# Performance work log

Hardware: AMD Instinct MI355X
Metric: run time of the kernel (lower is better)

The kernel has to match this reference:

```python
"""Hybrid interleaved decoder trunk: short gated convolution layers alternating with
LongNet-style dilated sliding-window attention layers, each followed by a dense SwiGLU FFN.

Inputs:
  x            (BATCH, SEQ, D_MODEL)           residual stream
  mix_norm     (DEPTH, D_MODEL)                RMSNorm gain before each token mixer
  ffn_norm     (DEPTH, D_MODEL)                RMSNorm gain before each FFN
  final_norm   (D_MODEL,)                      final RMSNorm gain
  conv_w_in    (N_CONV, D_MODEL, 3*D_MODEL)    combined projection -> [B gate | C gate | value]
  conv_kernel  (N_CONV, CONV_WIDTH, D_MODEL)   depthwise causal conv taps
  conv_w_out   (N_CONV, D_MODEL, D_MODEL)
  attn_w_qkv   (N_ATTN, D_MODEL, 3*D_MODEL)    single combined q/k/v projection (16 heads x 64)
  attn_w_out   (N_ATTN, D_MODEL, D_MODEL)
  rel_bias     (NUM_BUCKETS, N_HEADS)          T5 relative-position bias, shared by all layers
  ffn_w_gate   (DEPTH, D_MODEL, D_FF)
  ffn_w_up     (DEPTH, D_MODEL, D_FF)
  ffn_w_down   (DEPTH, D_FF, D_MODEL)
Output: (BATCH, SEQ, D_MODEL)
Layer i uses mixer (i mod 2): 0 -> short gated conv, 1 -> dilated attention.
"""
import math
import jax, jax.numpy as jnp
from jax import lax

D_MODEL = 1024
BATCH = 8
SEQ = 2048
DEPTH = 4

N_MIXERS = 2
N_HEADS = 16
HEAD_DIM = D_MODEL // N_HEADS
CONV_WIDTH = 3
BRANCHES = ((128, 1), (512, 4), (2048, 16))
NUM_BUCKETS = 32
MAX_DISTANCE = 2048
D_FF = ((8 * D_MODEL // 3 + 255) // 256) * 256
EPS = 1e-6
NEG_INF = -1e30


def rms_norm(x, g):
    xf = x.astype(jnp.float32)
    y = xf * lax.rsqrt(jnp.mean(xf * xf, axis=-1, keepdims=True) + EPS)
    return (y * g.astype(jnp.float32)).astype(x.dtype)


def t5_bucket(dist):
    """Causal T5 bucketing of non-negative distances into NUM_BUCKETS log-spaced buckets."""
    exact = NUM_BUCKETS // 2
    df = jnp.maximum(dist, 1).astype(jnp.float32)
    large = exact + (jnp.log(df / exact) / math.log(MAX_DISTANCE / exact)
                     * (NUM_BUCKETS - exact)).astype(jnp.int32)
    large = jnp.minimum(large, NUM_BUCKETS - 1)
    return jnp.where(dist < exact, dist, large)


def short_conv_mixer(h, w_in, conv_k, w_out):
    b, c, u = jnp.split(h @ w_in, 3, axis=-1)
    y = lax.conv_general_dilated(
        c * u, conv_k[:, None, :].astype(u.dtype),
        window_strides=(1,), padding=[(CONV_WIDTH - 1, 0)],
        dimension_numbers=("NWC", "WIO", "NWC"),
        feature_group_count=D_MODEL)
    return (b * y) @ w_out


def dilated_branch(q, k, v, rel_bias, window, dilation):
    """Query t attends to keys t - j*dilation, j = 0..window//dilation (causal).
    Keys are gathered by stride: positions are regrouped by residue mod dilation, which
    turns the pattern into a banded causal window over each strided subsequence.
    Returns normalised output (B,S,H,Dh) and log-denominator (B,S,H) in float32."""
    bsz, seq, nh, dh = q.shape
    blk = window // dilation
    L = seq // dilation
    nb = -(-L // blk)
    Lp = nb * blk

    def sub(t):
        t = t.reshape(bsz, L, dilation, nh, dh).transpose(0, 2, 1, 3, 4)
        t = jnp.pad(t, ((0, 0), (0, 0), (0, Lp - L), (0, 0), (0, 0)))
        return t.reshape(bsz, dilation, nb, blk, nh, dh)

    def with_prev(t):
        prev = jnp.pad(t, ((0, 0), (0, 0), (1, 0), (0, 0), (0, 0), (0, 0)))[:, :, :-1]
        return jnp.concatenate([prev, t], axis=3)

    qb = sub(q)
    kk = with_prev(sub(k))
    vv = with_prev(sub(v))

    s = jnp.einsum("brnqhd,brnkhd->brnhqk", qb, kk,
                   preferred_element_type=jnp.float32) * (HEAD_DIM ** -0.5)
    qi = jnp.arange(blk)[:, None]
    ki = jnp.arange(2 * blk)[None, :]
    rel = qi + blk - ki
    band = (rel >= 0) & (rel <= blk)
    valid_start = (jnp.arange(nb)[:, None, None] > 0) | (ki >= blk)[None]
    mask = band[None] & valid_start
    bias = rel_bias[t5_bucket(jnp.clip(rel, 0) * dilation)]
    s = s + bias.transpose(2, 0, 1).astype(jnp.float32)
    s = jnp.where(mask[:, None], s, NEG_INF)
    lse = jax.nn.logsumexp(s, axis=-1)
    p = jnp.exp(s - lse[..., None])
    o = jnp.einsum("brnhqk,brnkhd->brnqhd", p.astype(v.dtype), vv,
                   preferred_element_type=jnp.float32)

    o = o.reshape(bsz, dilation, Lp, nh, dh)[:, :, :L]
    o = o.transpose(0, 2, 1, 3, 4).reshape(bsz, seq, nh, dh)
    lse = lse.transpose(0, 1, 2, 4, 3).reshape(bsz, dilation, Lp, nh)[:, :, :L]
    lse = lse.transpose(0, 2, 1, 3).reshape(bsz, seq, nh)
    return o, lse


def dilated_attention_mixer(h, w_qkv, w_out, rel_bias):
    bsz, seq, _ = h.shape
    qkv = (h @ w_qkv).reshape(bsz, seq, 3, N_HEADS, HEAD_DIM)
    q, k, v = qkv[:, :, 0], qkv[:, :, 1], qkv[:, :, 2]
    outs, lses = [], []
    for window, dilation in BRANCHES:
        o, l = dilated_branch(q, k, v, rel_bias, window, dilation)
        outs.append(o)
        lses.append(l)
    alpha = jax.nn.softmax(jnp.stack(lses, axis=0), axis=0)
    o = jnp.sum(alpha[..., None] * jnp.stack(outs, axis=0), axis=0)
    return o.reshape(bsz, seq, D_MODEL).astype(h.dtype) @ w_out


def swiglu(h, w_gate, w_up, w_down):
    return (jax.nn.silu(h @ w_gate) * (h @ w_up)) @ w_down


def setup_inputs(seed: int = 0) -> dict:
    key = jax.random.key(seed)
    ks = jax.random.split(key, 14)
    n_conv = (DEPTH + 1) // 2
    n_attn = DEPTH // 2
    f32 = jnp.float32
    nrm = lambda k, shape, scale: jax.random.normal(k, shape, f32) * scale
    return {
        "x": nrm(ks[0], (BATCH, SEQ, D_MODEL), 1.0),
        "mix_norm": 1.0 + nrm(ks[1], (DEPTH, D_MODEL), 0.05),
        "ffn_norm": 1.0 + nrm(ks[2], (DEPTH, D_MODEL), 0.05),
        "final_norm": 1.0 + nrm(ks[3], (D_MODEL,), 0.05),
        "conv_w_in": nrm(ks[4], (n_conv, D_MODEL, 3 * D_MODEL), D_MODEL ** -0.5),
        "conv_kernel": nrm(ks[5], (n_conv, CONV_WIDTH, D_MODEL), CONV_WIDTH ** -0.5),
        "conv_w_out": nrm(ks[6], (n_conv, D_MODEL, D_MODEL), D_MODEL ** -0.5),
        "attn_w_qkv": nrm(ks[7], (n_attn, D_MODEL, 3 * D_MODEL), D_MODEL ** -0.5),
        "attn_w_out": nrm(ks[8], (n_attn, D_MODEL, D_MODEL), D_MODEL ** -0.5),
        "rel_bias": nrm(ks[9], (NUM_BUCKETS, N_HEADS), 0.2),
        "ffn_w_gate": nrm(ks[10], (DEPTH, D_MODEL, D_FF), D_MODEL ** -0.5),
        "ffn_w_up": nrm(ks[11], (DEPTH, D_MODEL, D_FF), D_MODEL ** -0.5),
        "ffn_w_down": nrm(ks[12], (DEPTH, D_FF, D_MODEL), D_FF ** -0.5),
    }


def reference(x, mix_norm, ffn_norm, final_norm, conv_w_in, conv_kernel, conv_w_out,
              attn_w_qkv, attn_w_out, rel_bias, ffn_w_gate, ffn_w_up, ffn_w_down):
    for i in range(DEPTH):
        h = rms_norm(x, mix_norm[i])
        j = i // N_MIXERS
        if i % N_MIXERS == 0:
            x = x + short_conv_mixer(h, conv_w_in[j], conv_kernel[j], conv_w_out[j])
        else:
            x = x + dilated_attention_mixer(h, attn_w_qkv[j], attn_w_out[j], rel_bias)
        h = rms_norm(x, ffn_norm[i])
        x = x + swiglu(h, ffn_w_gate[i], ffn_w_up[i], ffn_w_down[i])
    return rms_norm(x, final_norm)
```

## Files before the change

kernel.hip:

```cpp
#include <hip/hip_runtime.h>
#include <cstdio>
#include <cstdint>
namespace pg8 {
#define PG8_LAS __attribute__((address_space(3)))
typedef unsigned short bf16_t;
typedef short bf16x8 __attribute__((ext_vector_type(8)));
typedef float f32x4 __attribute__((ext_vector_type(4)));
typedef unsigned u32x4 __attribute__((ext_vector_type(4)));
constexpr int BM = 256, BK = 64, HALF = 128, HTB = HALF * BK * 2  , STAGE_BYTES = 8 * HTB, NXCD = 8, WGM = 4;

__host__ __device__ __forceinline__ int lds_byte(int r, int c) { const int st = (r >> 4) * 2 + (c >> 5), rr = r & 15, cc = c & 31, ob = rr * 64 + cc * 2; return st * 1024 + (ob ^ (((ob >> 9) & 1) << 5)); }
__host__ __device__ __forceinline__ void stage_rc(int b, int& R, int& C) { const int st = b / 1024, sb = b % 1024, swz = sb ^ (((sb >> 9) & 1) << 5); R = (st >> 1) * 16 + swz / 64; C = (st & 1) * 32 + (swz % 64) / 2; }
__host__ __device__ __forceinline__ int perm32(int rho) { const int n = rho >> 4, i = rho & 15; return 8 * (i >> 2) + 4 * n + (i & 3); }

struct Unit { int pm, pn, ord; };
struct Gemm { const bf16_t* A; const bf16_t* Bt; int M, N, K; };

struct StaticOrder {
    int nM, nN, nwg, G, c;
    __host__ __device__ void init(int M, int N, int G_, int c_) { nM = M / BM; nN = N / BM; nwg = nM * nN; G = G_; c = c_; }
    __host__ __device__ bool next(int i, Unit& u) const {
        const long L = (long)i * G + c; if (L >= nwg) return false;
        int wgid = (int)L; { const int q = nwg / NXCD, r = nwg % NXCD, xcd = wgid % NXCD, off = wgid / NXCD; wgid = (xcd < r ? xcd * (q + 1) : r * (q + 1) + (xcd - r) * q) + off; }
        const int nig = WGM * nN, gid = wgid / nig, fm = gid * WGM, gsz = (nM - fm) < WGM ? (nM - fm) : WGM;
        u.pm = fm + ((wgid % nig) % gsz); u.pn = (wgid % nig) / gsz; u.ord = i; return true;
    }
    __device__ __forceinline__ void a_ready(const Unit&) const {}
    __device__ __forceinline__ void done(const Unit&) const {}
    __device__ __forceinline__ void after_first_stage() const {}
};

constexpr int MROWS = 16384;
#ifndef USE_F16
#define USE_F16 0
#endif
typedef _Float16 h16x2 __attribute__((ext_vector_type(2))); typedef _Float16 h16x8 __attribute__((ext_vector_type(8))); typedef float f32x2c __attribute__((ext_vector_type(2)));
#if USE_F16
__device__ __forceinline__ unsigned cvt_pk_bf16(float lo, float hi) { const f32x2c v = {lo, hi}; return __builtin_bit_cast(unsigned, __builtin_convertvector(v, h16x2)); }
#define PG8_MFMA16(a, b, c) __builtin_amdgcn_mfma_f32_16x16x32_f16(__builtin_bit_cast(pg8::h16x8, (a)), __builtin_bit_cast(pg8::h16x8, (b)), (c), 0, 0, 0)
#else
typedef __bf16 bf16x2c __attribute__((ext_vector_type(2)));
__device__ __forceinline__ unsigned cvt_pk_bf16(float lo, float hi) { const f32x2c v = {lo, hi}; return __builtin_bit_cast(unsigned, __builtin_convertvector(v, bf16x2c)); }
#define PG8_MFMA16(a, b, c) __builtin_amdgcn_mfma_f32_16x16x32_bf16((a), (b), (c), 0, 0, 0)
#endif
__device__ __forceinline__ u32x4 pack8(const f32x4 v0, const f32x4 v1) { u32x4 w; w.x = cvt_pk_bf16(v0[0], v0[1]); w.y = cvt_pk_bf16(v0[2], v0[3]); w.z = cvt_pk_bf16(v1[0], v1[1]); w.w = cvt_pk_bf16(v1[2], v1[3]); return w; }
__device__ __forceinline__ float row_rstd(const float* ssq, int row) {
    const float s = (ssq[row] + ssq[MROWS + row]) + (ssq[2 * MROWS + row] + ssq[3 * MROWS + row]);
    return __builtin_amdgcn_rsqf(s * (1.0f / 1024.0f) + 1e-6f);
}
#define XPOSE_SETUP(stg_, wr_, wc_, fr_, fq_) const int xp_lane = (fq_) * 16 + (fr_), xp_tr = xp_lane >> 2, xp_tc = xp_lane & 3; PG8_LAS unsigned char* const xp_sl = (stg_) + ((wr_) * 4 + (wc_)) * 2048; \
    const int xp_wo = (fr_) * 64 + (((fq_) ^ ((fr_) >> 2)) << 4), xp_ro = xp_tr * 64 + ((xp_tc ^ (xp_tr >> 2)) << 4)
__device__ __forceinline__ u32x4 xpose_turn(PG8_LAS unsigned char* slot, int wo, int ro, const u32x4 v) { *(PG8_LAS u32x4*)(slot + wo) = v; return *(const PG8_LAS u32x4*)(slot + ro); }
#define XPOSE_TURN(slot_, v_) xpose_turn(xp_sl + (slot_) * 1024, xp_wo, xp_ro, (v_))
struct EpiQKV {
// ... 2 lines not shown
    __device__ __forceinline__ void operator()(const f32x4 (&acc)[2][2][4][2], const Unit& u, int wr, int wc, int fr, int fq) const {
        XPOSE_SETUP(stg, wr, wc, fr, fq);
        const int row0 = u.pm * BM + wr * 64 + xp_tr, col0 = u.pn * BM + wc * 32 + 8 * xp_tc;
        const float sc = (u.pn < 4) ? c2 : 1.0f;
#pragma unroll
        for (int ai = 0; ai < 2; ++ai)
#pragma unroll
            for (int m = 0; m < 4; ++m) { const int row = row0 + ai * HALF + m * 16; const float rs = this->rs[u.ord * BM + ai * HALF + wr * 64 + m * 16 + fr] * sc; bf16_t* rowp = O + (size_t)row * 3072 + col0;
#pragma unroll
                for (int bj = 0; bj < 2; ++bj) *(u32x4*)(rowp + bj * HALF) = XPOSE_TURN(bj, pack8(acc[ai][bj][m][0] * rs, acc[ai][bj][m][1] * rs)); }
    }
};
struct EpiConvIn {
    static constexpr bool PERM = true, AFTER_DRAIN = false;
    bf16_t* Bo; bf16_t* CU; const PG8_LAS float* rs; PG8_LAS unsigned char* stg;
    __device__ __forceinline__ void operator()(const f32x4 (&acc)[2][2][4][2], const Unit& u, int wr, int wc, int fr, int fq) const {
        XPOSE_SETUP(stg, wr, wc, fr, fq);
        const int row0 = u.pm * BM + wr * 64 + xp_tr;
        if (u.pn < 4) {
            const int col0 = u.pn * BM + wc * 32 + 8 * xp_tc;
#pragma unroll
            for (int ai = 0; ai < 2; ++ai)
#pragma unroll
                for (int m = 0; m < 4; ++m) { const int row = row0 + ai * HALF + m * 16; const float rs = this->rs[u.ord * BM + ai * HALF + wr * 64 + m * 16 + fr]; bf16_t* rowp = Bo + (size_t)row * 1024 + col0;
#pragma unroll
                    for (int bj = 0; bj < 2; ++bj) *(u32x4*)(rowp + bj * HALF) = XPOSE_TURN(bj, pack8(acc[ai][bj][m][0] * rs, acc[ai][bj][m][1] * rs)); }
        } else {
            const int col0 = (u.pn - 4) * HALF + wc * 32 + 8 * xp_tc;
#pragma unroll
            for (int ai = 0; ai < 2; ++ai)
#pragma unroll
                for (int m = 0; m < 4; ++m) { const int row = row0 + ai * HALF + m * 16; const float rs = this->rs[u.ord * BM + ai * HALF + wr * 64 + m * 16 + fr]; const float rs2 = rs * rs;
                    *(u32x4*)(CU + (size_t)row * 1024 + col0) = XPOSE_TURN(m & 1, pack8(acc[ai][0][m][0] * acc[ai][1][m][0] * rs2, acc[ai][0][m][1] * acc[ai][1][m][1] * rs2)); }
        }
    }
};
__device__ __forceinline__ f32x4 swiglu4(const f32x4 g, const f32x4 u, float rs) {
    const f32x4 gk = g * (rs * -1.4426950408889634f);
    f32x4 t; t[0] = __builtin_amdgcn_exp2f(gk[0]); t[1] = __builtin_amdgcn_exp2f(gk[1]); t[2] = __builtin_amdgcn_exp2f(gk[2]); t[3] = __builtin_amdgcn_exp2f(gk[3]);
    const f32x4 d = t + 1.0f;
    f32x4 r; r[0] = __builtin_amdgcn_rcpf(d[0]); r[1] = __builtin_amdgcn_rcpf(d[1]); r[2] = __builtin_amdgcn_rcpf(d[2]); r[3] = __builtin_amdgcn_rcpf(d[3]);
    return (g * u) * (r * (rs * rs));
}
struct EpiSwiGLU {
    static constexpr bool PERM = true, AFTER_DRAIN = false;
    bf16_t* Hd; const PG8_LAS float* rs; PG8_LAS unsigned char* stg;
    __device__ __forceinline__ void operator()(const f32x4 (&acc)[2][2][4][2], const Unit& u, int wr, int wc, int fr, int fq) const {
        XPOSE_SETUP(stg, wr, wc, fr, fq);
        const int row0 = u.pm * BM + wr * 64 + xp_tr, col0 = u.pn * HALF + wc * 32 + 8 * xp_tc;
#pragma unroll
        for (int ai = 0; ai < 2; ++ai)
#pragma unroll
            for (int m = 0; m < 4; ++m) { const int row = row0 + ai * HALF + m * 16; const float rs = this->rs[u.ord * BM + ai * HALF + wr * 64 + m * 16 + fr];
                *(u32x4*)(Hd + (size_t)row * 2816 + col0) = XPOSE_TURN(m & 1, pack8(swiglu4(acc[ai][0][m][0], acc[ai][1][m][0], rs), swiglu4(acc[ai][0][m][1], acc[ai][1][m][1], rs))); }
    }
};
__device__ __forceinline__ void unpack8f(const u32x4 w, f32x4& a, f32x4& b) {
#if USE_F16
    const unsigned w0 = w.x, w1 = w.y, w2 = w.z, w3 = w.w;
    const f32x2c p0 = __builtin_convertvector(__builtin_bit_cast(h16x2, w0), f32x2c), p1 = __builtin_convertvector(__builtin_bit_cast(h16x2, w1), f32x2c);
    const f32x2c p2 = __builtin_convertvector(__builtin_bit_cast(h16x2, w2), f32x2c), p3 = __builtin_convertvector(__builtin_bit_cast(h16x2, w3), f32x2c);
    a[0] = p0.x; a[1] = p0.y; a[2] = p1.x; a[3] = p1.y; b[0] = p2.x; b[1] = p2.y; b[2] = p3.x; b[3] = p3.y;
#else
    a[0] = __builtin_bit_cast(float, w.x << 16); a[1] = __builtin_bit_cast(float, w.x & 0xffff0000u); a[2] = __builtin_bit_cast(float, w.y << 16); a[3] = __builtin_bit_cast(float, w.y & 0xffff0000u);
    b[0] = __builtin_bit_cast(float, w.z << 16); b[1] = __builtin_bit_cast(float, w.z & 0xffff0000u); b[2] = __builtin_bit_cast(float, w.w << 16); b[3] = __builtin_bit_cast(float, w.w & 0xffff0000u);
#endif
}
struct EpiRes {
    static constexpr bool PERM = true, AFTER_DRAIN = true;
    bf16_t* xb; float* ssq;
    __device__ __forceinline__ void fused(f32x4 (&acc)[2][2][4][2], const Unit& u, int wr, int wc, int fr, int fq, PG8_LAS unsigned char* lds, int wid, int lane) const {
        PG8_LAS float* P = (PG8_LAS float*)lds;
        const int col0 = u.pn * BM + wc * 32 + 8 * fq;
        u32x4 xr[2][4][2];
#pragma unroll
        for (int ai = 0; ai < 2; ++ai)
#pragma unroll
// ... 34 lines not shown
#define PG8_SB(b, h) ((4 + (b) * 2 + (h)) * HTB)
#define PG8_STAGE(bufoff, gbase, voff) do { _Pragma("unroll") for (int _i = 0; _i < 2; ++_i) \
        __builtin_amdgcn_global_load_lds((const unsigned*)((const char*)(gbase) + (voff)[_i]), (PG8_LAS unsigned*)(lds + (bufoff) + ldsw + _i * 8192), 16, 0, 0); } while (0)
#define PG8_LDA(dst, b, h) do { _Pragma("unroll") for (int m = 0; m < 4; ++m) _Pragma("unroll") for (int k = 0; k < 2; ++k) dst[m][k] = *(const PG8_LAS bf16x8*)(lds + PG8_SA(b, h) + aoff + m * 2048 + k * 1024); } while (0)
#define PG8_LDB(dst, b, h) do { _Pragma("unroll") for (int n = 0; n < 2; ++n) _Pragma("unroll") for (int k = 0; k < 2; ++k) dst[n][k] = *(const PG8_LAS bf16x8*)(lds + PG8_SB(b, h) + boff + n * 2048 + k * 1024); } while (0)
#define PG8_MMA(ai, bj, At, Bt) do { __builtin_amdgcn_s_setprio(1); _Pragma("unroll") for (int m = 0; m < 4; ++m) _Pragma("unroll") for (int n = 0; n < 2; ++n) _Pragma("unroll") for (int k = 0; k < 2; ++k) \
        acc[ai][bj][m][n] = PG8_MFMA16(Bt[n][k], At[m][k], acc[ai][bj][m][n]); __builtin_amdgcn_s_setprio(0); } while (0)
#define PG8_WAIT_V(n) asm volatile("s_waitcnt vmcnt(" #n ")" ::: "memory")
#define PG8_WAIT_L(n) asm volatile("s_waitcnt lgkmcnt(" #n ")" ::: "memory")
#define PG8_BAR __builtin_amdgcn_s_barrier()
#define PG8_SCHED __builtin_amdgcn_sched_barrier(0)
    Unit cur, nxt; int ui = 0;
    if (!S.next(0, cur)) return;
    f32x4 acc[2][2][4][2];
#pragma unroll
    for (int a = 0; a < 2; ++a)
#pragma unroll
        for (int b = 0; b < 2; ++b)
#pragma unroll
            for (int m = 0; m < 4; ++m)
#pragma unroll
                for (int n = 0; n < 2; ++n) acc[a][b][m][n] = (f32x4){0.f, 0.f, 0.f, 0.f};
    bf16x8 At[4][2], B0[2][2], B1[2][2];
    const char* cA = (const char*)g.A + (size_t)cur.pm * tstep; const char* cB = (const char*)g.Bt + (size_t)cur.pn * tstep;
    S.a_ready(cur);
    if constexpr (SP2) {
        PG8_STAGE(PG8_SB(0, 0), cB, voffB); PG8_STAGE(PG8_SB(0, 1), cB + hstep, voffB); PG8_STAGE(PG8_SA(0, 0), cA, voffA); PG8_STAGE(PG8_SA(0, 1), cA + hstep, voffA);
        S.after_first_stage();
        if (wr == 1) PG8_BAR;
        PG8_WAIT_V(2); PG8_BAR;
        PG8_STAGE(PG8_SB(1, 0), cB + kstep, voffB); PG8_STAGE(PG8_SA(1, 0), cA + kstep, voffA); PG8_STAGE(PG8_SB(1, 1), cB + hstep + kstep, voffB);
        PG8_WAIT_V(6); PG8_BAR;
    } else {
        PG8_STAGE(PG8_SB(0, 0), cB, voffB); PG8_STAGE(PG8_SA(0, 0), cA, voffA); PG8_STAGE(PG8_SB(0, 1), cB + hstep, voffB); PG8_STAGE(PG8_SA(0, 1), cA + hstep, voffA);
        if (wr == 1) PG8_BAR;
        PG8_WAIT_V(4); PG8_BAR;
        PG8_STAGE(PG8_SB(1, 0), cB + kstep, voffB); PG8_STAGE(PG8_SA(1, 0), cA + kstep, voffA); PG8_STAGE(PG8_SB(1, 1), cB + hstep + kstep, voffB);
        PG8_WAIT_V(6); PG8_BAR;
    }
    for (;;) {
        const bool has_next = S.next(ui + 1, nxt);
        const char* nA = has_next ? (const char*)g.A + (size_t)nxt.pm * tstep : cA; const char* nB = has_next ? (const char*)g.Bt + (size_t)nxt.pn * tstep : cB;
        for (int t = 0; t < nt; t += 2) {
            const bool last = (t == nt - 2);
            const char* a1 = cA + (size_t)(t + 1) * kstep;
            const char* a2 = last ? nA : cA + (size_t)(t + 2) * kstep; const char* b2 = last ? nB : cB + (size_t)(t + 2) * kstep;
            const char* a3 = a2 + kstep; const char* b3 = b2 + kstep;
            if (last && has_next) S.a_ready(nxt);
            if constexpr (SP2) {
            PG8_LDB(B0, 0, 0); PG8_LDB(B1, 0, 1); PG8_SCHED; PG8_LDA(At, 0, 0); PG8_STAGE(PG8_SA(1, 1), a1 + hstep, voffA);
            PG8_WAIT_V(8); PG8_WAIT_L(0); PG8_BAR; PG8_MMA(0, 0, At, B0); PG8_MMA(0, 1, At, B1); PG8_BAR; PG8_SCHED;
            PG8_LDA(At, 0, 1); PG8_STAGE(PG8_SB(0, 0), b2, voffB); PG8_STAGE(PG8_SB(0, 1), b2 + hstep, voffB); PG8_STAGE(PG8_SA(0, 0), a2, voffA);
            PG8_WAIT_V(8); PG8_WAIT_L(0); PG8_BAR; PG8_MMA(1, 0, At, B0); PG8_MMA(1, 1, At, B1); PG8_BAR; PG8_SCHED;
            PG8_LDB(B0, 1, 0); PG8_LDB(B1, 1, 1); PG8_SCHED; PG8_LDA(At, 1, 0); PG8_STAGE(PG8_SA(0, 1), a2 + hstep, voffA);
            PG8_WAIT_V(8); PG8_WAIT_L(0); PG8_BAR; PG8_MMA(0, 0, At, B0); PG8_MMA(0, 1, At, B1); PG8_BAR; PG8_SCHED;
            PG8_LDA(At, 1, 1); PG8_STAGE(PG8_SB(1, 0), b3, voffB); PG8_STAGE(PG8_SB(1, 1), b3 + hstep, voffB); PG8_STAGE(PG8_SA(1, 0), a3, voffA);
            PG8_WAIT_V(8); PG8_WAIT_L(0); PG8_BAR; PG8_MMA(1, 0, At, B0); PG8_MMA(1, 1, At, B1); PG8_BAR; PG8_SCHED;
            } else {
            PG8_LDB(B0, 0, 0); PG8_SCHED; PG8_LDA(At, 0, 0); PG8_STAGE(PG8_SA(1, 1), a1 + hstep, voffA);
            PG8_WAIT_L(8); PG8_BAR; PG8_WAIT_L(0); PG8_MMA(0, 0, At, B0); PG8_BAR; PG8_SCHED;
            PG8_LDB(B1, 0, 1); PG8_STAGE(PG8_SB(0, 0), b2, voffB);
            PG8_BAR; PG8_WAIT_L(0); PG8_MMA(0, 1, At, B1); PG8_BAR;
            PG8_LDA(At, 0, 1); PG8_STAGE(PG8_SA(0, 0), a2, voffA);
            PG8_BAR; PG8_WAIT_L(0); PG8_MMA(1, 0, At, B0); PG8_BAR; PG8_SCHED;
            PG8_STAGE(PG8_SB(0, 1), b2 + hstep, voffB);
// ... 271 lines not shown
            _Pragma("unroll") for (int q = 0; q < 4; ++q) o8[64 * q] = (unsigned long long)pk2(v_[rr][q].x, v_[rr][q].y) | ((unsigned long long)pk2(v_[rr][q].z, v_[rr][q].w) << 32); \
            if (F.lane < 4) ssq[(size_t)F.lane * M + (m_) + rr] = (F.lane == 0) ? s[rr] : 0.f; } } while (0)
#pragma unroll
    for (int tr = 0; tr < 4; ++tr) { const int m = 2 * gw + 2 * NGW * tr; if (m < M) P0_ROWS(xv[tr], m); }
    for (int m = 2 * gw + 8 * NGW; m < M; m += 2 * NGW) {
        f32x4 v[2][4];
#pragma unroll
        for (int rr = 0; rr < 2; ++rr) { const GAS f32x4* xr = (const GAS f32x4*)(P.x + (size_t)(m + rr) * D) + F.lane;
#pragma unroll
            for (int q = 0; q < 4; ++q) v[rr][q] = __builtin_nontemporal_load(&xr[64 * q]); }
        P0_ROWS(v, m);
    }
#undef P0_ROWS
}

__device__ __forceinline__ void unpack8(const v4u w, float (&f)[8]) {
    f32x4 a, b; pg8::unpack8f(w, a, b);
    f[0] = a[0]; f[1] = a[1]; f[2] = a[2]; f[3] = a[3]; f[4] = b[0]; f[5] = b[1]; f[6] = b[2]; f[7] = b[3];
}
__device__ __forceinline__ void conv_pass(Frame& F, const bf16* Bo, const bf16* CU, const float* ck, bf16* G) {
    const int nthr = F.G * NWAVES * 64;
    for (int item = F.vcu * (NWAVES * 64) + F.tid; item < (M / 16) * 128; item += nthr) {
        const int cg = item & 127, rb = item >> 7, t0 = rb * 16, c0 = cg * 8;
        float k0[8], k1[8], k2[8];
#pragma unroll
        for (int i = 0; i < 8; ++i) { k0[i] = ck[c0 + i]; k1[i] = ck[1024 + c0 + i]; k2[i] = ck[2048 + c0 + i]; }
        float p2[8], p1[8];
        if ((t0 & (SEQ - 1)) == 0) {
#pragma unroll
            for (int i = 0; i < 8; ++i) { p2[i] = 0.f; p1[i] = 0.f; }
        } else {
            unpack8(*(const GAS v4u*)(CU + (size_t)(t0 - 2) * 1024 + c0), p2); unpack8(*(const GAS v4u*)(CU + (size_t)(t0 - 1) * 1024 + c0), p1);
        }
        v4u cw[16], bw[16];
#pragma unroll
        for (int r = 0; r < 16; ++r) { cw[r] = *(const GAS v4u*)(CU + (size_t)(t0 + r) * 1024 + c0); bw[r] = *(const GAS v4u*)(Bo + (size_t)(t0 + r) * 1024 + c0); }
#pragma unroll
        for (int r = 0; r < 16; ++r) {
            float cur[8], bb[8]; unpack8(cw[r], cur); unpack8(bw[r], bb);
            float g[8];
#pragma unroll
            for (int i = 0; i < 8; ++i) { g[i] = bb[i] * (k0[i] * p2[i] + k1[i] * p1[i] + k2[i] * cur[i]); p2[i] = p1[i]; p1[i] = cur[i]; }
            v4u o; o.x = pk2(g[0], g[1]); o.y = pk2(g[2], g[3]); o.z = pk2(g[4], g[5]); o.w = pk2(g[6], g[7]);
            *(GAS v4u*)(G + (size_t)(t0 + r) * 1024 + c0) = o;
        }
    }
}

__device__ __forceinline__ int t5_bucket(int d) {
    if (d < 16) return d;
    int b = 16;
    b += (d >= 22); b += (d >= 30); b += (d >= 40); b += (d >= 54); b += (d >= 73); b += (d >= 99); b += (d >= 134); b += (d >= 182);
    b += (d >= 246); b += (d >= 332); b += (d >= 450); b += (d >= 609); b += (d >= 825); b += (d >= 1117); b += (d >= 1513);
    return b;
}
__device__ __forceinline__ void attn_simple(Frame& F, const bf16* QKV, const float* rel_bias, bf16* O) {
    LAS float* qs = (LAS float*)(F.lds + RING_OFF + F.wave * 4096);
    LAS float* ps = qs + 64;
    const int gw = F.vcu * NWAVES + F.wave, NGW = F.G * NWAVES, lane = F.lane;
// ... 45 lines not shown
typedef float f32x2_t __attribute__((ext_vector_type(2))); typedef __bf16 bf16x2_t __attribute__((ext_vector_type(2)));
constexpr int KIMG_OFF = 0, VIMG_OFF = 49152, WL_OFF = 98304, WL_BYTES = 5120, TBL_OFF = WL_OFF + 8 * WL_BYTES;
constexpr int TBL_CP = 208, TBL_G = 4 * TBL_CP;
static_assert(TBL_OFF + 3 * TBL_G * 4 <= LDSCTL_OFF, "attention LDS map");
__device__ __forceinline__ int crow(int r, int hi) { return (r & 3) + 8 * (r >> 2) + 4 * hi; }
__device__ __forceinline__ unsigned cvtpk(float lo, float hi) { return pg8::cvt_pk_bf16(lo, hi); }
#if USE_F16
#define ATT_MFMA32(a, b, c) __builtin_amdgcn_mfma_f32_32x32x16_f16(__builtin_bit_cast(pg8::h16x8, (a)), __builtin_bit_cast(pg8::h16x8, (b)), (c), 0, 0, 0)
#else
#define ATT_MFMA32(a, b, c) __builtin_amdgcn_mfma_f32_32x32x16_bf16((a), (b), (c), 0, 0, 0)
#endif
__device__ __forceinline__ s16x4 vtr(const LAS unsigned char* p) { return __builtin_bit_cast(s16x4, __builtin_amdgcn_ds_read_tr16_b64_v4i16((LAS v4i16_t*)p)); }
__device__ __forceinline__ void build_tables(Frame& F, const float* rel_bias, int h) {
    LAS float* tbl = (LAS float*)(F.lds + TBL_OFF);
    for (int i = F.tid; i < 3 * TBL_G; i += NWAVES * 64) { const int g = i / TBL_G, e = i % TBL_G, s = e / TBL_CP, m = e % TBL_CP; const int n = m + s, rel = 159 - n;
        const int dil = (g == 0) ? 1 : (g == 1) ? 4 : 16;
        tbl[i] = (n < 192 && rel >= 0 && rel <= 128) ? rel_bias[t5_bucket(rel * dil) * NH + h] * LOG2E : -1e30f; }
}
template <int PH>
__device__ __forceinline__ void attn_phase(Frame& F, const bf16* QKV, const float* rel_bias, bf16* MIXp, bf16* O1p, float* LSE) {
    const int bh = F.vcu >> 1, c = F.vcu & 1, b = bh >> 4, h = bh & 15, w = F.wave, lane = F.lane;
    const int c31 = lane & 31, hi = lane >> 5;
    const size_t rowb = (size_t)b * SEQ;
    LAS unsigned char* Kimg = F.lds + KIMG_OFF; LAS unsigned char* Vimg = F.lds + VIMG_OFF;
    LAS unsigned char* wl = F.lds + WL_OFF + w * WL_BYTES;
    LAS float* wsf = (LAS float*)(wl + 4096);
    const LAS float* tblb = (const LAS float*)(F.lds + TBL_OFF);
    constexpr int NCH = (PH == 0) ? 8 : 4;
#define ATT_CHUNK(ci_, g_, resA_, resB_, c0_) do { if (PH == 0) { const int id_ = c + 2 * (ci_); \
            if (id_ < 8) { g_ = 0; resA_ = 0; c0_ = 256 * id_; } else { g_ = 1; resA_ = (id_ - 8) >> 1; c0_ = 256 * (((id_ - 8) & 1) ^ (((id_ - 8) >> 1) & 1)); } resB_ = resA_; } \
        else { const int id_ = c * 4 + (ci_); g_ = 2; resA_ = 2 * id_; resB_ = 2 * id_ + 1; c0_ = 0; } } while (0)
    const int lane_lr = (w < 4) ? 8 * w + (lane >> 3) : 16 * ((w - 4) & 1) + (lane >> 2);
    const int lane_co = (w < 4) ? 1024 + h * 64 + 8 * ((lane & 7) ^ ((4 * (w & 1) + (lane >> 4)) & 7)) : 2048 + h * 64 + 32 * ((w - 4) >> 1) + 8 * (lane & 3);
#define ATT_LOADCHUNK(ci_) do { int g_, ra_, rb_, c0_; ATT_CHUNK(ci_, g_, ra_, rb_, c0_); const int dil_ = (g_ == 0) ? 1 : (g_ == 1) ? 4 : 16; (void)rb_; \
        const size_t stride_ = (size_t)32 * dil_ * 3072; \
        if (PH == 0) { const bf16* base_ = QKV + ((long)rowb + (long)((c0_ - 128 + lane_lr) * dil_ + ra_)) * 3072 + lane_co; \
            if (c0_ != 0) { _Pragma("unroll") for (int i = 0; i < 4; ++i) pre[i] = *(const GAS v4u*)(base_ + i * stride_); } \
            _Pragma("unroll") for (int i = 4; i < 12; ++i) pre[i] = *(const GAS v4u*)(base_ + i * stride_); } \
        else { const bf16* base_ = QKV + (rowb + (size_t)(lane_lr * dil_ + ra_)) * 3072 + lane_co; \
            _Pragma("unroll") for (int i = 4; i < 8; ++i) { pre[i] = *(const GAS v4u*)(base_ + (i - 4) * stride_); pre[i + 4] = *(const GAS v4u*)(base_ + 3072 + (i - 4) * stride_); } } } while (0)
    v4u pre[12];
#define ATT_LOADQ(ci_) do { int g_, ra_, rb_, c0_; ATT_CHUNK(ci_, g_, ra_, rb_, c0_); const int dil_ = (g_ == 0) ? 1 : (g_ == 1) ? 4 : 16; \
        const int res_ = (PH == 1 && w >= 4) ? rb_ : ra_; const int m0_ = (PH == 1) ? 32 * ((w < 4) ? w : 7 - w) : c0_ + 32 * w; \
        const bf16* qp_ = QKV + (rowb + (size_t)((m0_ + c31) * dil_ + res_)) * 3072 + h * 64 + 8 * hi; \
        _Pragma("unroll") for (int s = 0; s < 4; ++s) qf[s] = *(const bf16x8*)(qp_ + 16 * s); } while (0)
    ATT_LOADCHUNK(0);
    if (PH == 0) build_tables(F, rel_bias, h);
    for (int ci = 0; ci < NCH; ++ci) {
        int g, resA, resB, c0; ATT_CHUNK(ci, g, resA, resB, c0);
        const int dil = (g == 0) ? 1 : (g == 1) ? 4 : 16;
        const int res = (PH == 1 && w >= 4) ? resB : resA;
        const int m0 = (PH == 1) ? 32 * ((w < 4) ? w : 7 - w) : c0 + 32 * w;
        const int tb0 = (PH == 1) ? ((w < 4) ? 0 : 4) + (m0 >> 5) : w;
        const int nskip = (m0 >= 128) ? 0 : 4 - (m0 >> 5);
        bf16x8 qf[4]; ATT_LOADQ(ci);
        __syncthreads();
        { LAS unsigned char* dst = ((w < 4) ? Kimg + w * 1024 : Vimg + (w - 4) * 1024) + lane * 16;
          if (PH == 0 && c0 != 0) {
#pragma unroll
            for (int i = 0; i < 4; ++i) *(LAS v4u*)(dst + i * 4096) = pre[i]; }
#pragma unroll
          for (int i = 4; i < 12; ++i) *(LAS v4u*)(dst + i * 4096) = pre[i]; }
        const int tq = (m0 + c31) * dil + res;
        float l0n = 0.f, l1n = 0.f;
        if (PH == 1) { l0n = LSE[(rowb + tq) * NH + h]; l1n = LSE[((size_t)M + rowb + tq) * NH + h]; }
        LDS_WAIT();
        __syncthreads();
        if (ci + 1 < NCH) ATT_LOADCHUNK(ci + 1);
        float mx = 0.f, ls = 0.f;
        f32x16 o[2];
        float zacc = 0.f; asm volatile("" : "+v"(zacc));
#pragma unroll
        for (int r = 0; r < 16; ++r) { o[0][r] = zacc; o[1][r] = zacc; }
        const int loff = ((lane >> 4) & 1) * 32 + (lane & 3) * 8 + (4 * hi + ((lane & 15) >> 2)) * 64;
        const int ta = 31 - c31 + 4 * hi, ts = ta & 3; const LAS f32x4* tb = (const LAS f32x4*)(tblb + g * TBL_G + ts * TBL_CP + (ta - ts));
        const LAS unsigned char* kbase = Kimg + tb0 * 4096 + c31 * 128; const LAS unsigned char* vbase = Vimg + tb0 * 4096;
#define ATT_QK(dst, kt_) do { const LAS f32x4* tq_ = tb + 8 * (kt_); _Pragma("unroll") for (int j = 0; j < 4; ++j) { const f32x4 t4 = tq_[2 * j]; dst[4 * j + 0] = t4[0]; dst[4 * j + 1] = t4[1]; dst[4 * j + 2] = t4[2]; dst[4 * j + 3] = t4[3]; } \
                const LAS unsigned char* kp_ = kbase + (kt_) * 4096; \
                _Pragma("unroll") for (int s = 0; s < 4; ++s) { const bf16x8 kf = *(const LAS bf16x8*)(kp_ + (((2 * s + hi) ^ ((c31 >> 1) & 7)) << 4)); dst = ATT_MFMA32(kf, qf[s], dst); } } while (0)
#define ATT_PV(a_, kt_) do { const LAS unsigned char* slot = vbase + (kt_) * 4096; \
                _Pragma("unroll") for (int ks = 0; ks < 2; ++ks) { \
                    v4u pw; pw.x = cvtpk(a_[8 * ks + 0], a_[8 * ks + 1]); pw.y = cvtpk(a_[8 * ks + 2], a_[8 * ks + 3]); pw.z = cvtpk(a_[8 * ks + 4], a_[8 * ks + 5]); pw.w = cvtpk(a_[8 * ks + 6], a_[8 * ks + 7]); \
                    const bf16x8 pa = __builtin_bit_cast(bf16x8, pw); \
                    osum = ATT_MFMA32(ones, pa, osum); \
                    _Pragma("unroll") for (int dh = 0; dh < 2; ++dh) { \
                        const s16x4 lo = vtr(slot + (dh * 2 + ks) * 1024 + loff), hh = vtr(slot + (dh * 2 + ks) * 1024 + loff + 512); \
                        const bf16x8 vb = (bf16x8){lo[0], lo[1], lo[2], lo[3], hh[0], hh[1], hh[2], hh[3]}; \
                        o[dh] = ATT_MFMA32(pa, vb, o[dh]); } } } while (0)
// ... 43 lines not shown
                const size_t off = (rowb + (size_t)((m0 + row) * dil + res)) * 1024 + h * 64 + ch * 8;
                m0w[i] = *(const GAS v4u*)(MIXp + off); o1w[i] = *(const GAS v4u*)(O1p + off); }
        }
        if (hi == 0) wsf[c31] = __builtin_amdgcn_rcpf(ls);
        float a0w = 0.f, a1w = 0.f, a2w = 0.f;
        if (PH == 1) {
            const float l2 = mx + __builtin_amdgcn_logf(ls), l0 = l0n, l1 = l1n;
            const float mm = fmaxf(l2, fmaxf(l0, l1)); const float w0 = __builtin_amdgcn_exp2f(l0 - mm), w1 = __builtin_amdgcn_exp2f(l1 - mm), w2 = __builtin_amdgcn_exp2f(l2 - mm);
            const float iw = __builtin_amdgcn_rcpf(w0 + w1 + w2);
            if (hi == 0) { wsf[32 + 3 * c31 + 0] = w0 * iw; wsf[32 + 3 * c31 + 1] = w1 * iw; wsf[32 + 3 * c31 + 2] = w2 * iw; }
        }
        LDS_WAIT(); asm volatile("" ::: "memory");
        LAS bf16* stg = (LAS bf16*)wl;
#pragma unroll
        for (int r = 0; r < 16; ++r) { const int qr = crow(r, hi); const float rl = wsf[qr];
            const unsigned pk = cvtpk(o[0][r] * rl, o[1][r] * rl);
            stg[qr * 64 + c31] = (bf16)(pk & 0xffffu); stg[qr * 64 + 32 + c31] = (bf16)(pk >> 16); }
        LDS_WAIT(); asm volatile("" ::: "memory");
        if (PH == 0) {
            bf16* Odst = (g == 0) ? MIXp : O1p;
#pragma unroll
            for (int i = 0; i < 4; ++i) { const int row = i * 8 + (lane >> 3), ch = lane & 7; const v4u v = *(const LAS v4u*)(stg + row * 64 + ch * 8);
                *(GAS v4u*)(Odst + (rowb + (size_t)((m0 + row) * dil + res)) * 1024 + h * 64 + ch * 8) = v; }
            if (hi == 0) LSE[((size_t)g * M + rowb + tq) * NH + h] = mx + __builtin_amdgcn_logf(ls);
        } else {
#pragma unroll
            for (int i = 0; i < 4; ++i) { const int row = i * 8 + (lane >> 3), ch = lane & 7;
                a0w = wsf[32 + 3 * row + 0]; a1w = wsf[32 + 3 * row + 1]; a2w = wsf[32 + 3 * row + 2];
                const size_t off = (rowb + (size_t)((m0 + row) * dil + res)) * 1024 + h * 64 + ch * 8;
                float f0[8], f1[8], f2[8]; unpack8(m0w[i], f0); unpack8(o1w[i], f1); unpack8(*(const LAS v4u*)(stg + row * 64 + ch * 8), f2);
                float y[8];
#pragma unroll
                for (int e = 0; e < 8; ++e) y[e] = a0w * f0[e] + a1w * f1[e] + a2w * f2[e];
                v4u ov; ov.x = pk2(y[0], y[1]); ov.y = pk2(y[2], y[3]); ov.z = pk2(y[4], y[5]); ov.w = pk2(y[6], y[7]);
                *(GAS v4u*)(MIXp + off) = ov; }
        }
        LDS_WAIT(); asm volatile("" ::: "memory");
    }
    __syncthreads();
#undef ATT_CHUNK
#undef ATT_LOADCHUNK
#undef ATT_LOADQ
}
}

__device__ __forceinline__ void final_norm_pass(Frame& F, const bf16* xb, const float* g, float* out) {
    const int gw = F.vcu * NWAVES + F.wave;
// ... 150 lines not shown
#endif
#if DUP_ATT
#define REPATT(...) { __VA_ARGS__ __syncthreads(); __VA_ARGS__ }
#else
#define REPATT(...) __VA_ARGS__
#endif
#if DUP_CONV
#define REPCONV(...) { __VA_ARGS__ __syncthreads(); __VA_ARGS__ }
#else
#define REPCONV(...) __VA_ARGS__
#endif
#define SEAMG(k) do { if (IN(k) && IN((k) + 1)) { xcd_barrier(bar); if (DUP_BAR) xcd_barrier(bar); } } while (0)
#define SEAM(k) do { if (IN(k) && IN((k) + 1)) { if (local_mode) xcc_local_barrier(bar, lseq); else xcd_barrier(bar); if (DUP_BAR) { if (local_mode) xcc_local_barrier(bar, lseq); else xcd_barrier(bar); } } } while (0)
    if (IN(0)) { p0_prologue(F, P); if (DUP_P0) { __syncthreads(); p0_prologue(F, P); } } SEAMG(0);
    if (lo == 0 && hi == NPHASE && F.G == 256 && !NO_LOCAL) {
        if (F.tid == 0) { unsigned ok = 1u;
#pragma unroll
            for (unsigned jx = 0; jx < 16; ++jx) { const unsigned cx = xb_ld(&bar.bar[XB_XCNT(jx)]); ok &= (cx == (jx < 8u ? 32u : 0u)) ? 1u : 0u; }
            F.MISC[11] = ok; }
        __syncthreads();
        local_mode = F.MISC[11] != 0u;
        if (local_mode) { const int rank = (int)F.MISC[10], xcc = (int)bar.x; cid = rank * 8 + xcc; F.vcu = xcc * 32 + rank; }
    }
#define LAYER(li) do { \
        constexpr int j = (li) >> 1; constexpr bool is_attn = ((li) & 1) != 0; constexpr int p0 = 1 + 6 * (li); \
        const unsigned char* wl = ws + WS_W + (size_t)(li) * W_LAYER; \
        if (IN(p0)) REPG1({ pg8::Gemm g{XB, (const bf16*)(wl + W_IN_OFF), M, 3072, 1024}; RstdOrder S; S.init(M, 3072, F.G, cid); S.load(F, SSQ); \
            if (is_attn) { pg8::EpiQKV E{ACT, (const LAS float*)(F.lds + RSTD_OFF), C2, F.lds + XPOSE_OFF}; pg8::gemm_phase<pg8::EpiQKV, RstdOrder, true, true>(F.lds + RING_OFF, g, S, E); } \
            else { pg8::EpiConvIn E{ACT, ACT + (size_t)M * 1024, (const LAS float*)(F.lds + RSTD_OFF), F.lds + XPOSE_OFF}; pg8::gemm_phase<pg8::EpiConvIn, RstdOrder, true, true>(F.lds + RING_OFF, g, S, E); } }) \
        SEAM(p0); \
        if (IN(p0 + 1)) { if (is_attn) REPATT({ if (ATTN_SIMPLE) attn_simple(F, ACT, P.rel_bias, MIX); else att::attn_phase<0>(F, ACT, P.rel_bias, MIX, (bf16*)P.out, (float*)((char*)P.out + 32 * MiB)); }) \
                          else REPCONV({ conv_pass(F, ACT, ACT + (size_t)M * 1024, P.conv_kernel + (size_t)j * 3 * 1024, MIX); }) } \
        SEAM(p0 + 1); \
        if (is_attn && !ATTN_SIMPLE) { if (IN(p0 + 2)) att::attn_phase<1>(F, ACT, P.rel_bias, MIX, (bf16*)P.out, (float*)((char*)P.out + 32 * MiB)); SEAM(p0 + 2); } \
        if (IN(p0 + 3)) { pg8::Gemm g{MIX, (const bf16*)(wl + W_OUT_OFF), M, 1024, 1024}; pg8::StaticOrder S; S.init(M, 1024, F.G, cid); \
            pg8::EpiRes E{XB, SSQ}; pg8::gemm_phase<pg8::EpiRes, pg8::StaticOrder, false, true>(F.lds + RING_OFF, g, S, E); } \
        SEAM(p0 + 3); \
        if (IN(p0 + 4)) REPG3({ pg8::Gemm g{XB, (const bf16*)(wl + W_GU_OFF), M, 5632, 1024}; RstdOrder S; S.init(M, 5632, F.G, cid); S.load(F, SSQ); \
            pg8::EpiSwiGLU E{ACT, (const LAS float*)(F.lds + RSTD_OFF), F.lds + XPOSE_OFF}; pg8::gemm_phase<pg8::EpiSwiGLU, RstdOrder, true, true>(F.lds + RING_OFF, g, S, E); }) \
        if (IN(p0 + 4)) { if ((li) + 1 < DEPTH && cid >= 128) { __syncthreads(); convert_layer_weights(F, P, (li) + 1, (cid - 128) * NWAVES + F.wave, 128 * NWAVES, 0); } }   \
        SEAM(p0 + 4); \
        if (IN(p0 + 5)) { pg8::Gemm g{ACT, (const bf16*)(wl + W_DN_OFF), M, 1024, 2816}; pg8::StaticOrder S; S.init(M, 1024, F.G, cid); \
            if ((li) + 1 < DEPTH) { pg8::EpiRes E{XB, SSQ}; pg8::gemm_phase<pg8::EpiRes, pg8::StaticOrder, false, true>(F.lds + RING_OFF, g, S, E); } \
            else { EpiResFinal E{XB, SSQ, P.final_norm, P.out, &bar, &lseq, local_mode, IN(NPHASE - 1)}; pg8::gemm_phase<EpiResFinal, pg8::StaticOrder, false, true>(F.lds + RING_OFF, g, S, E); } } \
        if ((li) + 1 < DEPTH) SEAMG(p0 + 5); \
    } while (0)
    LAYER(0); LAYER(1); LAYER(2); LAYER(3);
}

#ifndef MK_PER_PHASE
#define MK_PER_PHASE 0
#endif
extern "C" void kernel_launch(void* const* d_in, const int* in_sizes, int n_in, void* d_out, int out_size, void* d_ws, size_t ws_size, hipStream_t stream) {
    static int grid = 0;
    if (grid == 0) {
        if (n_in != 13 || in_sizes[0] != M * D || out_size != M * D || ws_size < WS_END) { fprintf(stderr, "kernel_launch: unexpected shapes (n_in %d, in0 %d, out %d, ws %zu)\n", n_in, n_in > 0 ? in_sizes[0] : -1, out_size, ws_size); grid = -1; return; }
        int dev = 0, cus = 0, per_cu = 0;
        if (hipGetDevice(&dev) != hipSuccess || hipDeviceGetAttribute(&cus, hipDeviceAttributeMultiprocessorCount, dev) != hipSuccess) { grid = -1; return; }
        if (hipFuncSetAttribute((const void*)mk_fwd, hipFuncAttributeMaxDynamicSharedMemorySize, LDS_BYTES) != hipSuccess) { fprintf(stderr, "kernel_launch: hipFuncSetAttribute failed\n"); grid = -1; return; }
        if (hipOccupancyMaxActiveBlocksPerMultiprocessor(&per_cu, (const void*)mk_fwd, NWAVES * 64, LDS_BYTES) != hipSuccess || per_cu < 1) { fprintf(stderr, "kernel_launch: occupancy query says %d blocks per CU\n", per_cu); (void)hipGetLastError(); grid = -1; return; }
        grid = cus;
        if (grid != 256) fprintf(stderr, "kernel_launch: %d CUs; this kernel is laid out for 256\n", grid);
    }
    if (grid < 0) return;
    (void)hipMemsetAsync((char*)d_ws + WS_CTL, 0, CTL_ZERO_BYTES, stream);
    Args a{};
    for (int i = 0; i < 13; ++i) a.in[i] = (const float*)d_in[i];
    a.out = (float*)d_out; a.ws = (unsigned char*)d_ws;
// ... 8 lines not shown
```

Baseline: 1.630 ms.

## Slab-partition activation buffers per batch and replace global seam with weight-ready flag

Activation buffers (conv B/CU, SwiGLU hidden) are now laid out in per-batch slabs with gaps, and the GEMM A-pointer adds a per-256-row-group gap so each 2048-row batch lives in its own region, with attention O1/LSE scratch also offset per batch. The next layer's weight conversion is split into two parts, one before and one after the gate/up GEMM, and a per-layer counter is signalled when it finishes. The down-projection seam then waits on that counter plus a local seam in local mode instead of a full global barrier. The aim is better memory locality per batch and less global synchronisation, at the cost of more complex address arithmetic and subtle ordering requirements.

After: 1.598 ms, median of 3. Within noise of the previous version (-1.9%).

```diff
diff --git a/kernel.hip b/kernel.hip
--- a/kernel.hip
+++ b/kernel.hip
@@ -14,7 +14,7 @@
 __host__ __device__ __forceinline__ int perm32(int rho) { const int n = rho >> 4, i = rho & 15; return 8 * (i >> 2) + 4 * n + (i & 3); }
 
 struct Unit { int pm, pn, ord; };
-struct Gemm { const bf16_t* A; const bf16_t* Bt; int M, N, K; };
+struct Gemm { const bf16_t* A; const bf16_t* Bt; int M, N, K; long gapA; };
 
 struct StaticOrder {
     int nM, nN, nwg, G, c;
@@ -30,6 +30,7 @@
     __device__ __forceinline__ void after_first_stage() const {}
 };
 
+constexpr size_t SLAB_ELEMS = 6291456, SLAB_GAP_HID = SLAB_ELEMS - (size_t)2048 * 2816, SLAB_GAP_BC = SLAB_ELEMS - (size_t)2048 * 1024, SLAB_CU_OFF = (size_t)2048 * 1024;
 constexpr int MROWS = 16384;
 #ifndef USE_F16
 #define USE_F16 0
@@ -78,7 +79,7 @@
 #pragma unroll
             for (int ai = 0; ai < 2; ++ai)
 #pragma unroll
-                for (int m = 0; m < 4; ++m) { const int row = row0 + ai * HALF + m * 16; const float rs = this->rs[u.ord * BM + ai * HALF + wr * 64 + m * 16 + fr]; bf16_t* rowp = Bo + (size_t)row * 1024 + col0;
+                for (int m = 0; m < 4; ++m) { const int row = row0 + ai * HALF + m * 16; const float rs = this->rs[u.ord * BM + ai * HALF + wr * 64 + m * 16 + fr]; bf16_t* rowp = Bo + (size_t)row * 1024 + (size_t)(row >> 11) * SLAB_GAP_BC + col0;
 #pragma unroll
                     for (int bj = 0; bj < 2; ++bj) *(u32x4*)(rowp + bj * HALF) = XPOSE_TURN(bj, pack8(acc[ai][bj][m][0] * rs, acc[ai][bj][m][1] * rs)); }
         } else {
@@ -87,7 +88,7 @@
             for (int ai = 0; ai < 2; ++ai)
 #pragma unroll
                 for (int m = 0; m < 4; ++m) { const int row = row0 + ai * HALF + m * 16; const float rs = this->rs[u.ord * BM + ai * HALF + wr * 64 + m * 16 + fr]; const float rs2 = rs * rs;
-                    *(u32x4*)(CU + (size_t)row * 1024 + col0) = XPOSE_TURN(m & 1, pack8(acc[ai][0][m][0] * acc[ai][1][m][0] * rs2, acc[ai][0][m][1] * acc[ai][1][m][1] * rs2)); }
+                    *(u32x4*)(CU + (size_t)row * 1024 + (size_t)(row >> 11) * SLAB_GAP_BC + col0) = XPOSE_TURN(m & 1, pack8(acc[ai][0][m][0] * acc[ai][1][m][0] * rs2, acc[ai][0][m][1] * acc[ai][1][m][1] * rs2)); }
         }
     }
 };
@@ -108,7 +109,7 @@
         for (int ai = 0; ai < 2; ++ai)
 #pragma unroll
             for (int m = 0; m < 4; ++m) { const int row = row0 + ai * HALF + m * 16; const float rs = this->rs[u.ord * BM + ai * HALF + wr * 64 + m * 16 + fr];
-                *(u32x4*)(Hd + (size_t)row * 2816 + col0) = XPOSE_TURN(m & 1, pack8(swiglu4(acc[ai][0][m][0], acc[ai][1][m][0], rs), swiglu4(acc[ai][0][m][1], acc[ai][1][m][1], rs))); }
+                *(u32x4*)(Hd + (size_t)row * 2816 + (size_t)(row >> 11) * SLAB_GAP_HID + col0) = XPOSE_TURN(m & 1, pack8(swiglu4(acc[ai][0][m][0], acc[ai][1][m][0], rs), swiglu4(acc[ai][0][m][1], acc[ai][1][m][1], rs))); }
     }
 };
 __device__ __forceinline__ void unpack8f(const u32x4 w, f32x4& a, f32x4& b) {
@@ -189,7 +190,7 @@
 #pragma unroll
                 for (int n = 0; n < 2; ++n) acc[a][b][m][n] = (f32x4){0.f, 0.f, 0.f, 0.f};
     bf16x8 At[4][2], B0[2][2], B1[2][2];
-    const char* cA = (const char*)g.A + (size_t)cur.pm * tstep; const char* cB = (const char*)g.Bt + (size_t)cur.pn * tstep;
+    const char* cA = (const char*)g.A + (size_t)cur.pm * tstep + (size_t)(cur.pm >> 3) * (size_t)g.gapA; const char* cB = (const char*)g.Bt + (size_t)cur.pn * tstep;
     S.a_ready(cur);
     if constexpr (SP2) {
         PG8_STAGE(PG8_SB(0, 0), cB, voffB); PG8_STAGE(PG8_SB(0, 1), cB + hstep, voffB); PG8_STAGE(PG8_SA(0, 0), cA, voffA); PG8_STAGE(PG8_SA(0, 1), cA + hstep, voffA);
@@ -207,7 +208,7 @@
     }
     for (;;) {
         const bool has_next = S.next(ui + 1, nxt);
-        const char* nA = has_next ? (const char*)g.A + (size_t)nxt.pm * tstep : cA; const char* nB = has_next ? (const char*)g.Bt + (size_t)nxt.pn * tstep : cB;
+        const char* nA = has_next ? (const char*)g.A + (size_t)nxt.pm * tstep + (size_t)(nxt.pm >> 3) * (size_t)g.gapA : cA; const char* nB = has_next ? (const char*)g.Bt + (size_t)nxt.pn * tstep : cB;
         for (int t = 0; t < nt; t += 2) {
             const bool last = (t == nt - 2);
             const char* a1 = cA + (size_t)(t + 1) * kstep;
@@ -525,6 +526,7 @@
     const int nthr = F.G * NWAVES * 64;
     for (int item = F.vcu * (NWAVES * 64) + F.tid; item < (M / 16) * 128; item += nthr) {
         const int cg = item & 127, rb = item >> 7, t0 = rb * 16, c0 = cg * 8;
+        const size_t sg = (size_t)(t0 >> 11) * pg8::SLAB_GAP_BC;
         float k0[8], k1[8], k2[8];
 #pragma unroll
         for (int i = 0; i < 8; ++i) { k0[i] = ck[c0 + i]; k1[i] = ck[1024 + c0 + i]; k2[i] = ck[2048 + c0 + i]; }
@@ -533,11 +535,11 @@
 #pragma unroll
             for (int i = 0; i < 8; ++i) { p2[i] = 0.f; p1[i] = 0.f; }
         } else {
-            unpack8(*(const GAS v4u*)(CU + (size_t)(t0 - 2) * 1024 + c0), p2); unpack8(*(const GAS v4u*)(CU + (size_t)(t0 - 1) * 1024 + c0), p1);
+            unpack8(*(const GAS v4u*)(CU + sg + (size_t)(t0 - 2) * 1024 + c0), p2); unpack8(*(const GAS v4u*)(CU + sg + (size_t)(t0 - 1) * 1024 + c0), p1);
         }
         v4u cw[16], bw[16];
 #pragma unroll
-        for (int r = 0; r < 16; ++r) { cw[r] = *(const GAS v4u*)(CU + (size_t)(t0 + r) * 1024 + c0); bw[r] = *(const GAS v4u*)(Bo + (size_t)(t0 + r) * 1024 + c0); }
+        for (int r = 0; r < 16; ++r) { cw[r] = *(const GAS v4u*)(CU + sg + (size_t)(t0 + r) * 1024 + c0); bw[r] = *(const GAS v4u*)(Bo + sg + (size_t)(t0 + r) * 1024 + c0); }
 #pragma unroll
         for (int r = 0; r < 16; ++r) {
             float cur[8], bb[8]; unpack8(cw[r], cur); unpack8(bw[r], bb);
@@ -629,6 +631,7 @@
     const int bh = F.vcu >> 1, c = F.vcu & 1, b = bh >> 4, h = bh & 15, w = F.wave, lane = F.lane;
     const int c31 = lane & 31, hi = lane >> 5;
     const size_t rowb = (size_t)b * SEQ;
+    O1p += (size_t)b * 2097152; LSE = (float*)((char*)LSE + (size_t)b * (8u << 20) + (4u << 20));
     LAS unsigned char* Kimg = F.lds + KIMG_OFF; LAS unsigned char* Vimg = F.lds + VIMG_OFF;
     LAS unsigned char* wl = F.lds + WL_OFF + w * WL_BYTES;
     LAS float* wsf = (LAS float*)(wl + 4096);
@@ -670,7 +673,7 @@
           for (int i = 4; i < 12; ++i) *(LAS v4u*)(dst + i * 4096) = pre[i]; }
         const int tq = (m0 + c31) * dil + res;
         float l0n = 0.f, l1n = 0.f;
-        if (PH == 1) { l0n = LSE[(rowb + tq) * NH + h]; l1n = LSE[((size_t)M + rowb + tq) * NH + h]; }
+        if (PH == 1) { l0n = LSE[(size_t)tq * NH + h]; l1n = LSE[((size_t)SEQ + tq) * NH + h]; }
         LDS_WAIT();
         __syncthreads();
         if (ci + 1 < NCH) ATT_LOADCHUNK(ci + 1);
@@ -760,7 +763,7 @@
 #pragma unroll
             for (int i = 0; i < 4; ++i) { const int row = i * 8 + (lane >> 3), ch = lane & 7; const v4u v = *(const LAS v4u*)(stg + row * 64 + ch * 8);
                 *(GAS v4u*)(Odst + (rowb + (size_t)((m0 + row) * dil + res)) * 1024 + h * 64 + ch * 8) = v; }
-            if (hi == 0) LSE[((size_t)g * M + rowb + tq) * NH + h] = mx + __builtin_amdgcn_logf(ls);
+            if (hi == 0) LSE[((size_t)g * SEQ + tq) * NH + h] = mx + __builtin_amdgcn_logf(ls);
         } else {
 #pragma unroll
             for (int i = 0; i < 4; ++i) { const int row = i * 8 + (lane >> 3), ch = lane & 7;
@@ -957,28 +960,35 @@
         local_mode = F.MISC[11] != 0u;
         if (local_mode) { const int rank = (int)F.MISC[10], xcc = (int)bar.x; cid = rank * 8 + xcc; F.vcu = xcc * 32 + rank; }
     }
+#define WREADY(l) (12288 + 16 * (l))
+    const bool wflag = local_mode && F.G == 256 && IN(0) && IN(NPHASE - 1);
 #define LAYER(li) do { \
         constexpr int j = (li) >> 1; constexpr bool is_attn = ((li) & 1) != 0; constexpr int p0 = 1 + 6 * (li); \
         const unsigned char* wl = ws + WS_W + (size_t)(li) * W_LAYER; \
         if (IN(p0)) REPG1({ pg8::Gemm g{XB, (const bf16*)(wl + W_IN_OFF), M, 3072, 1024}; RstdOrder S; S.init(M, 3072, F.G, cid); S.load(F, SSQ); \
             if (is_attn) { pg8::EpiQKV E{ACT, (const LAS float*)(F.lds + RSTD_OFF), C2, F.lds + XPOSE_OFF}; pg8::gemm_phase<pg8::EpiQKV, RstdOrder, true, true>(F.lds + RING_OFF, g, S, E); } \
-            else { pg8::EpiConvIn E{ACT, ACT + (size_t)M * 1024, (const LAS float*)(F.lds + RSTD_OFF), F.lds + XPOSE_OFF}; pg8::gemm_phase<pg8::EpiConvIn, RstdOrder, true, true>(F.lds + RING_OFF, g, S, E); } }) \
+            else { pg8::EpiConvIn E{ACT, ACT + pg8::SLAB_CU_OFF, (const LAS float*)(F.lds + RSTD_OFF), F.lds + XPOSE_OFF}; pg8::gemm_phase<pg8::EpiConvIn, RstdOrder, true, true>(F.lds + RING_OFF, g, S, E); } }) \
         SEAM(p0); \
-        if (IN(p0 + 1)) { if (is_attn) REPATT({ if (ATTN_SIMPLE) attn_simple(F, ACT, P.rel_bias, MIX); else att::attn_phase<0>(F, ACT, P.rel_bias, MIX, (bf16*)P.out, (float*)((char*)P.out + 32 * MiB)); }) \
-                          else REPCONV({ conv_pass(F, ACT, ACT + (size_t)M * 1024, P.conv_kernel + (size_t)j * 3 * 1024, MIX); }) } \
+        if (IN(p0 + 1)) { if (is_attn) REPATT({ if (ATTN_SIMPLE) attn_simple(F, ACT, P.rel_bias, MIX); else att::attn_phase<0>(F, ACT, P.rel_bias, MIX, (bf16*)P.out, (float*)P.out); }) \
+                          else REPCONV({ conv_pass(F, ACT, ACT + pg8::SLAB_CU_OFF, P.conv_kernel + (size_t)j * 3 * 1024, MIX); }) } \
         SEAM(p0 + 1); \
-        if (is_attn && !ATTN_SIMPLE) { if (IN(p0 + 2)) att::attn_phase<1>(F, ACT, P.rel_bias, MIX, (bf16*)P.out, (float*)((char*)P.out + 32 * MiB)); SEAM(p0 + 2); } \
+        if (is_attn && !ATTN_SIMPLE) { if (IN(p0 + 2)) att::attn_phase<1>(F, ACT, P.rel_bias, MIX, (bf16*)P.out, (float*)P.out); SEAM(p0 + 2); } \
         if (IN(p0 + 3)) { pg8::Gemm g{MIX, (const bf16*)(wl + W_OUT_OFF), M, 1024, 1024}; pg8::StaticOrder S; S.init(M, 1024, F.G, cid); \
             pg8::EpiRes E{XB, SSQ}; pg8::gemm_phase<pg8::EpiRes, pg8::StaticOrder, false, true>(F.lds + RING_OFF, g, S, E); } \
         SEAM(p0 + 3); \
+        if (IN(p0 + 4)) { if ((li) + 1 < DEPTH && cid >= 128) { convert_layer_weights(F, P, (li) + 1, (cid - 128) * NWAVES + F.wave, 128 * NWAVES, 1); __syncthreads(); } } \
         if (IN(p0 + 4)) REPG3({ pg8::Gemm g{XB, (const bf16*)(wl + W_GU_OFF), M, 5632, 1024}; RstdOrder S; S.init(M, 5632, F.G, cid); S.load(F, SSQ); \
             pg8::EpiSwiGLU E{ACT, (const LAS float*)(F.lds + RSTD_OFF), F.lds + XPOSE_OFF}; pg8::gemm_phase<pg8::EpiSwiGLU, RstdOrder, true, true>(F.lds + RING_OFF, g, S, E); }) \
-        if (IN(p0 + 4)) { if ((li) + 1 < DEPTH && cid >= 128) { __syncthreads(); convert_layer_weights(F, P, (li) + 1, (cid - 128) * NWAVES + F.wave, 128 * NWAVES, 0); } }   \
+        if (IN(p0 + 4)) { if ((li) + 1 < DEPTH && cid >= 128) { __syncthreads(); convert_layer_weights(F, P, (li) + 1, (cid - 128) * NWAVES + F.wave, 128 * NWAVES, 2); \
+            if (wflag) { asm volatile("s_waitcnt vmcnt(0)" ::: "memory"); __syncthreads(); \
+                if (F.tid == 0) { __builtin_amdgcn_fence(__ATOMIC_RELEASE, "agent"); asm volatile("s_waitcnt vmcnt(0)" ::: "memory"); xb_add(&bar.bar[WREADY((li) + 1)], 1u); } } } } \
         SEAM(p0 + 4); \
-        if (IN(p0 + 5)) { pg8::Gemm g{ACT, (const bf16*)(wl + W_DN_OFF), M, 1024, 2816}; pg8::StaticOrder S; S.init(M, 1024, F.G, cid); \
+        if (IN(p0 + 5)) { pg8::Gemm g{ACT, (const bf16*)(wl + W_DN_OFF), M, 1024, 2816, (long)(pg8::SLAB_GAP_HID * 2)}; pg8::StaticOrder S; S.init(M, 1024, F.G, cid); \
             if ((li) + 1 < DEPTH) { pg8::EpiRes E{XB, SSQ}; pg8::gemm_phase<pg8::EpiRes, pg8::StaticOrder, false, true>(F.lds + RING_OFF, g, S, E); } \
             else { EpiResFinal E{XB, SSQ, P.final_norm, P.out, &bar, &lseq, local_mode, IN(NPHASE - 1)}; pg8::gemm_phase<EpiResFinal, pg8::StaticOrder, false, true>(F.lds + RING_OFF, g, S, E); } } \
-        if ((li) + 1 < DEPTH) SEAMG(p0 + 5); \
+        if ((li) + 1 < DEPTH) { if (wflag) { if (F.tid == 0) XB_SPIN(xb_ld(&bar.bar[WREADY((li) + 1)]) < 128u, bar.bar);     \
+                SEAM(p0 + 5); } \
+            else SEAMG(p0 + 5); } \
     } while (0)
     LAYER(0); LAYER(1); LAYER(2); LAYER(3);
 }
```
